# Kernel optimization log

Measured on AMD Instinct MI355X. Metric: run time of the kernel, lower is better.

## Reference

```python
"""Hybrid streaming-encoder residual block (Hymba-style parallel head groups).

One trunk layer (DEPTH = 1) followed by a final RMSNorm:
  h   = RMSNorm(x)
  P   = h @ w_in     single combined projection whose columns are partitioned into
                     [sb_q | sb_k | sb_v | ret_q | ret_k | ret_v | ret_gate]
  A   = stick-breaking attention on group 1 (16 heads x 128), strictly causal, no positions
  R   = chunkwise-recurrent multi-scale retention on group 2 (8 heads x 256), rotary q/k,
        per-head GroupNorm, swish output gate
  x   = x + concat(RMSNorm_g(A), R) @ w_out
  x   = x + relu(RMSNorm(x) @ w_up)^2 @ w_down
  out = RMSNorm(x)
Inputs: x (BATCH, SEQ, D_MODEL) float32 plus per-layer parameters stacked on a leading
DEPTH axis. Output: (BATCH, SEQ, D_MODEL).
"""
import jax, jax.numpy as jnp
from jax import lax

D_MODEL = 4096
BATCH = 2
SEQ = 8192
DEPTH = 1

CHUNK = 64
Q_BLOCK = 128
SB_HEADS = 16
SB_HEAD_DIM = 128
SB_WIDTH = SB_HEADS * SB_HEAD_DIM
RET_HEADS = 8
RET_HEAD_DIM = 256
RET_WIDTH = RET_HEADS * RET_HEAD_DIM
MIX_WIDTH = SB_WIDTH + RET_WIDTH
IN_WIDTH = 3 * SB_WIDTH + 4 * RET_WIDTH
D_FF = 4 * D_MODEL
ROPE_BASE = 10000.0
EPS = 1e-6


def rms_norm(x, g):
    xf = x.astype(jnp.float32)
    y = xf * lax.rsqrt(jnp.mean(xf * xf, axis=-1, keepdims=True) + EPS)
    return (y * g.astype(jnp.float32)).astype(x.dtype)


def to_heads(t, n_heads):
    b, s, w = t.shape
    return t.reshape(b, s, n_heads, w // n_heads).transpose(0, 2, 1, 3)


def from_heads(t):
    b, h, s, d = t.shape
    return t.transpose(0, 2, 1, 3).reshape(b, s, h * d)


def stick_breaking_attention(q, k, v):
    """q, k, v: (B, H, S, Dh). A[t,s] = beta[t,s] * prod_{s<j<t} (1 - beta[t,j]), s < t."""
    b, h, s, dh = q.shape
    scale = dh ** -0.5
    outs = []
    for start in range(0, s, Q_BLOCK):
        end = start + Q_BLOCK
        qb = q[:, :, start:end]
        kp = k[:, :, :end]
        vp = v[:, :, :end]
        z = jnp.einsum('bhqd,bhkd->bhqk', qb, kp).astype(jnp.float32) * scale
        t_pos = start + jnp.arange(Q_BLOCK)[:, None]
        s_pos = jnp.arange(end)[None, :]
        mask = s_pos < t_pos
        log_beta = jax.nn.log_sigmoid(z)
        log_one_minus = jnp.where(mask, log_beta - z, 0.0)
        tail = lax.cumsum(log_one_minus, axis=3, reverse=True) - log_one_minus
        a = jnp.where(mask, jnp.exp(log_beta + tail), 0.0)
        outs.append(jnp.einsum('bhqk,bhkd->bhqd', a.astype(vp.dtype), vp))
    return jnp.concatenate(outs, axis=2)


def rotary(x, pos):
    """x: (B, H, S, D) float32, pos: (S,) int32 absolute positions."""
    half = x.shape[-1] // 2
    inv_freq = ROPE_BASE ** (-jnp.arange(half, dtype=jnp.float32) / half)
    ang = pos.astype(jnp.float32)[:, None] * inv_freq[None, :]
    cos, sin = jnp.cos(ang), jnp.sin(ang)
    x1, x2 = x[..., :half], x[..., half:]
    return jnp.concatenate([x1 * cos - x2 * sin, x2 * cos + x1 * sin], axis=-1)


def retention_chunkwise(q, k, v):
    """Multi-scale retention, chunkwise-recurrent form. q, k: (B,H,S,Dk), v: (B,H,S,Dv), float32."""
    b, h, s, dk = q.shape
    dv = v.shape[-1]
    n = s // CHUNK
    log_gamma = jnp.log1p(-(2.0 ** (-5.0 - jnp.arange(h, dtype=jnp.float32))))
    idx = jnp.arange(CHUNK, dtype=jnp.float32)
    rel = idx[:, None] - idx[None, :]
    decay_mask = jnp.where(rel >= 0.0,
                           jnp.exp(log_gamma[:, None, None] * jnp.maximum(rel, 0.0)), 0.0)
    q_decay = jnp.exp(log_gamma[:, None] * (idx + 1.0))
    k_decay = jnp.exp(log_gamma[:, None] * (CHUNK - 1.0 - idx))
    chunk_decay = jnp.exp(log_gamma * CHUNK)

    qc = q.reshape(b, h, n, CHUNK, dk)
    kc = k.reshape(b, h, n, CHUNK, dk)
    vc = v.reshape(b, h, n, CHUNK, dv)
    scores = jnp.einsum('bhncd,bhnmd->bhncm', qc, kc) * decay_mask[None, :, None]
    inner = jnp.einsum('bhncm,bhnme->bhnce', scores, vc)

    def step(state, xs):
        q_i, k_i, v_i = xs
        cross = jnp.einsum('bhcd,bhde->bhce', q_i, state) * q_decay[None, :, :, None]
        state = state * chunk_decay[None, :, None, None] + jnp.einsum(
            'bhcd,bhce->bhde', k_i * k_decay[None, :, :, None], v_i)
        return state, cross

    xs = (jnp.moveaxis(qc, 2, 0), jnp.moveaxis(kc, 2, 0), jnp.moveaxis(vc, 2, 0))
    state0 = jnp.zeros((b, h, dk, dv), jnp.float32)
    _, cross = lax.scan(step, state0, xs)
    cross = jnp.moveaxis(cross, 0, 2)
    return (inner + cross).reshape(b, h, s, dv)


def head_group_norm(y, g):
    """Per-head layer normalisation of (B,H,S,D), then flatten heads and apply gain."""
    mu = jnp.mean(y, axis=-1, keepdims=True)
    yc = y - mu
    yn = yc * lax.rsqrt(jnp.mean(yc * yc, axis=-1, keepdims=True) + EPS)
    return from_heads(yn) * g.astype(jnp.float32)


def setup_inputs(seed: int = 0) -> dict:
    key = jax.random.key(seed)
    ks = jax.random.split(key, 10)
    f32 = jnp.float32

    def gain(k, n):
        return 1.0 + 0.02 * jax.random.normal(k, (DEPTH, n), f32)

    return {
        "x": jax.random.normal(ks[0], (BATCH, SEQ, D_MODEL), f32),
        "attn_norm_g": gain(ks[1], D_MODEL),
        "w_in": jax.random.normal(ks[2], (DEPTH, D_MODEL, IN_WIDTH), f32) * D_MODEL ** -0.5,
        "sb_norm_g": gain(ks[3], SB_WIDTH),
        "ret_norm_g": gain(ks[4], RET_WIDTH),
        "w_out": jax.random.normal(ks[5], (DEPTH, MIX_WIDTH, D_MODEL), f32) * MIX_WIDTH ** -0.5,
        "mlp_norm_g": gain(ks[6], D_MODEL),
        "w_up": jax.random.normal(ks[7], (DEPTH, D_MODEL, D_FF), f32) * D_MODEL ** -0.5,
        "w_down": jax.random.normal(ks[8], (DEPTH, D_FF, D_MODEL), f32) * D_FF ** -0.5,
        "final_norm_g": 1.0 + 0.02 * jax.random.normal(ks[9], (D_MODEL,), f32),
    }


def reference(x, attn_norm_g, w_in, sb_norm_g, ret_norm_g, w_out, mlp_norm_g, w_up, w_down,
              final_norm_g):
    s = x.shape[1]
    pos = jnp.arange(s, dtype=jnp.int32)
    for l in range(DEPTH):
        h = rms_norm(x, attn_norm_g[l])
        proj = h @ w_in[l]
        o = 0
        sb_q = proj[..., o:o + SB_WIDTH]; o += SB_WIDTH
        sb_k = proj[..., o:o + SB_WIDTH]; o += SB_WIDTH
        sb_v = proj[..., o:o + SB_WIDTH]; o += SB_WIDTH
        r_q = proj[..., o:o + RET_WIDTH]; o += RET_WIDTH
        r_k = proj[..., o:o + RET_WIDTH]; o += RET_WIDTH
        r_v = proj[..., o:o + RET_WIDTH]; o += RET_WIDTH
        r_g = proj[..., o:o + RET_WIDTH]

        sb = stick_breaking_attention(to_heads(sb_q, SB_HEADS), to_heads(sb_k, SB_HEADS),
                                      to_heads(sb_v, SB_HEADS))
        sb = rms_norm(from_heads(sb), sb_norm_g[l])

        rq = rotary(to_heads(r_q, RET_HEADS).astype(jnp.float32), pos)
        rk = rotary(to_heads(r_k, RET_HEADS).astype(jnp.float32), pos) * RET_HEAD_DIM ** -0.5
        rv = to_heads(r_v, RET_HEADS).astype(jnp.float32)
        ret = head_group_norm(retention_chunkwise(rq, rk, rv), ret_norm_g[l])
        ret = (jax.nn.silu(r_g.astype(jnp.float32)) * ret).astype(x.dtype)

        mixed = jnp.concatenate([sb.astype(x.dtype), ret], axis=-1)
        x = x + mixed @ w_out[l]

        h2 = rms_norm(x, mlp_norm_g[l])
        x = x + jnp.square(jax.nn.relu(h2 @ w_up[l])) @ w_down[l]
    return rms_norm(x, final_norm_g)
```

## Files before the change

### kernel.hip

```cpp
#include <hip/hip_runtime.h>
#include <cstdio>
#include <cstdint>

namespace pg8 {
#define PG8_LAS __attribute__((address_space(3)))
typedef unsigned short bf16_t;
typedef short bf16x8 __attribute__((ext_vector_type(8)));
typedef float f32x4 __attribute__((ext_vector_type(4)));
typedef unsigned u32x4 __attribute__((ext_vector_type(4)));
constexpr int BM = 256, BK = 64, HALF = 128, HTB = HALF * BK * 2, STAGE_BYTES = 8 * HTB, NXCD = 8, WGM = 8;

__host__ __device__ __forceinline__ int lds_byte(int r, int c) { const int st = (r >> 4) * 2 + (c >> 5), rr = r & 15, cc = c & 31, ob = rr * 64 + cc * 2; return st * 1024 + (ob ^ (((ob >> 9) & 1) << 5)); }
__host__ __device__ __forceinline__ void stage_rc(int b, int& R, int& C) { const int st = b / 1024, sb = b % 1024, swz = sb ^ (((sb >> 9) & 1) << 5); R = (st >> 1) * 16 + swz / 64; C = (st & 1) * 32 + (swz % 64) / 2; }
__host__ __device__ __forceinline__ int perm32(int rho) { const int n = rho >> 4, i = rho & 15; return 8 * (i >> 2) + 4 * n + (i & 3); }

struct Unit { int pm, pn; };
struct Gemm { const bf16_t* A; const bf16_t* Bt; int M, N, K; };

struct StaticOrder {
    int nM, nN, nwg, G, c, wgm;
    __host__ __device__ void init(int M, int N, int G_, int c_, int wgm_ = WGM) { nM = M / BM; nN = N / BM; nwg = nM * nN; G = G_; c = c_; wgm = wgm_; }
    __host__ __device__ bool next(int i, Unit& u) const {
        const long L = (long)i * G + c; if (L >= nwg) return false;
        int wgid = (int)L; { const int q = nwg / NXCD, r = nwg % NXCD, xcd = wgid % NXCD, off = wgid / NXCD; wgid = (xcd < r ? xcd * (q + 1) : r * (q + 1) + (xcd - r) * q) + off; }
// ... 113 lines not shown
    }
    PG8_WAIT_V(0);
    if constexpr (!ALIGN_EPI) { if (wr == 0) PG8_BAR; }
    PG8_BAR;
#undef PG8_SA
#undef PG8_SB
#undef PG8_STAGE
#undef PG8_LDA
#undef PG8_LDB
#undef PG8_MMA
#undef PG8_WAIT_V
#undef PG8_WAIT_L
#undef PG8_BAR
#undef PG8_SCHED
}
}

constexpr int NWAVES = 8;
#ifndef MK_N_LAUNCHES
#define MK_N_LAUNCHES 1
#endif
constexpr int PER_PHASE = 12;
constexpr int N_LAUNCHES = MK_N_LAUNCHES;
#ifndef WGM_P1
#define WGM_P1 8
#endif
#ifndef WGM_P6
#define WGM_P6 8
#endif
#ifndef WGM_P8
#define WGM_P8 8
#endif
#ifndef WGM_P9
#define WGM_P9 8
#endif
#ifndef GEMM_SP2
#define GEMM_SP2 true
#endif
#ifndef GEMM_ALIGN
#define GEMM_ALIGN true
#endif

constexpr int BATCH = 2, T = 8192, D = 4096, M = BATCH * T;
constexpr int SBH = 16, SBD = 128, RH = 8, RD = 256;
constexpr int NIN = 14336, FF = 16384;
constexpr int C_SBQ = 0, C_SBK = 2048, C_SBV = 4096, C_RQ = 6144, C_RK = 8192, C_RV = 10240, C_RG = 12288;
constexpr float EPS = 1e-6f;
constexpr float QSCALE = 0.12751743082459868f;

constexpr size_t MiB = 1u << 20;
constexpr size_t WS_CTL = 0, CTL_ZERO_BYTES = 1 * MiB;
constexpr size_t WS_XN = 1 * MiB;
constexpr size_t WS_WIN = 129 * MiB;
constexpr size_t WS_MIX = 129 * MiB;
constexpr size_t WS_MLP = 1 * MiB;
constexpr size_t WS_WOUT = 257 * MiB;
constexpr size_t WS_PROJ = 289 * MiB;
constexpr size_t WS_HID = 289 * MiB;
constexpr size_t WS_ROPE = 801 * MiB;
constexpr size_t WS_STATE = 809 * MiB;
constexpr size_t WS_ATT = 801 * MiB;
constexpr size_t WS_PART1 = 929 * MiB;
constexpr size_t WS_END = 935 * MiB;
constexpr int CW_TMO = 0, CW_CODE = 1, CW_BAR = 4096;

constexpr int RING_OFF = 0, RING_BYTES = 135168;
constexpr int LDSCTL_OFF = RING_BYTES, MISC_OFF = LDSCTL_OFF + 320;
constexpr int LDS_BYTES = 147456;

#define GAS __attribute__((address_space(1)))
#define LAS __attribute__((address_space(3)))
typedef unsigned short bf16;
typedef unsigned v4u __attribute__((ext_vector_type(4)));
typedef unsigned v2u __attribute__((ext_vector_type(2)));
typedef float f32x4 __attribute__((ext_vector_type(4)));
typedef GAS unsigned gu32;
#define RLX_AGENT __ATOMIC_RELAXED, __HIP_MEMORY_SCOPE_AGENT
#define LDS_WAIT() asm volatile("s_waitcnt lgkmcnt(0)" ::: "memory")
#define VM_WAIT() asm volatile("s_waitcnt vmcnt(0)" ::: "memory")
__device__ __forceinline__ unsigned f2bf(float f) { unsigned u = __builtin_bit_cast(unsigned, f); return (u + 0x7fffu + ((u >> 16) & 1u)) >> 16; }
__device__ __forceinline__ unsigned pk2(float lo, float hi) { return f2bf(lo) | (f2bf(hi) << 16); }
__device__ __forceinline__ float bf_lo(unsigned w) { return __builtin_bit_cast(float, w << 16); }
__device__ __forceinline__ float bf_hi(unsigned w) { return __builtin_bit_cast(float, w & 0xffff0000u); }

#define XB_TMO      128
#define XB_XCNT(j)  (256  + 64 * (j))
#define XB_XSUB(j)  (1280 + 64 * (j))
// ... 40 lines not shown
        unsigned nloc = b.st[0], nx = b.st[1];
        if (nloc == 0u) { xcd_barrier_complete(bar, b.x, nloc, nx); b.st[0] = nloc; b.st[1] = nx; }
        const unsigned old = xb_add(&bar[XB_XSUB(b.x)], 1u);
        const unsigned gen = old / nloc;
        if (old + 1u == (gen + 1u) * nloc) {
            __builtin_amdgcn_fence(__ATOMIC_RELEASE, "agent");
            asm volatile("s_waitcnt vmcnt(0)" ::: "memory");
            const unsigned og = xb_add(&bar[XB_TOP], 1u);
            const unsigned tg = og / nx;
            if (og + 1u == (tg + 1u) * nx) xb_add(&bar[XB_TOPGEN], 1u);
            else XB_SPIN(xb_ld(&bar[XB_TOPGEN]) == tg, bar);
            __builtin_amdgcn_fence(__ATOMIC_ACQUIRE, "agent");
            xb_add(&bar[XB_XGEN(b.x)], 1u);
            asm volatile("s_waitcnt vmcnt(0)" ::: "memory");
        } else {
            XB_SPIN(xb_ld(&bar[XB_XGEN(b.x)]) == gen, bar);
            __builtin_amdgcn_fence(__ATOMIC_ACQUIRE, "agent");
            asm volatile("s_waitcnt vmcnt(0)" ::: "memory");
        }
    }
    __syncthreads();
}

struct Frame {
    LAS unsigned char* lds;
    volatile LAS unsigned* MISC;
    gu32* ctl;
    int tid, lane, wave;
    int vcu, G;
    const float* x; float* out;
    const float *g_attn, *w_in, *g_sb, *g_ret, *w_out, *g_mlp, *w_up, *w_down, *g_fin;
    bf16 *XN, *WIN, *WOUT, *PROJ, *MIX, *WUP, *HID, *WDOWN, *ATT, *MLP;
    float *SBO, *ROPE, *UT, *PART1, *PARTSB, *RSTDX; bf16* ST;
};

__device__ __forceinline__ float wave_sum(float v) {
#pragma unroll
    for (int o = 1; o < 64; o <<= 1) v += __shfl_xor(v, o);
    return v;
}
__device__ __forceinline__ void p0_transpose_item(const float* W, int K, int N, bf16* WT, LAS float* scr, int item, int lane, const float* gk) {
    const int nblk = N / 32, kb = item / nblk, nb = item % nblk, k0 = 64 * kb, n0 = 32 * nb;
    float tv[32];
#pragma unroll
    for (int i = 0; i < 32; ++i) tv[i] = W[(size_t)(k0 + 2 * i + (lane >> 5)) * N + n0 + (lane & 31)];
    if (gk) {
#pragma unroll
        for (int i = 0; i < 32; ++i) tv[i] *= gk[k0 + 2 * i + (lane >> 5)];
    }
#pragma unroll
    for (int i = 0; i < 32; ++i) scr[(2 * i + (lane >> 5)) * 33 + (lane & 31)] = tv[i];
    LDS_WAIT(); asm volatile("" ::: "memory");
    const int c = lane & 7;
#pragma unroll
    for (int j = 0; j < 4; ++j) { const int n = (lane >> 3) + 8 * j; const LAS float* s = scr + (8 * c) * 33 + n;
        v4u o; o.x = pk2(s[0 * 33], s[1 * 33]); o.y = pk2(s[2 * 33], s[3 * 33]); o.z = pk2(s[4 * 33], s[5 * 33]); o.w = pk2(s[6 * 33], s[7 * 33]);
        *(GAS v4u*)(WT + (size_t)(n0 + n) * K + k0 + 8 * c) = o; }
    LDS_WAIT(); asm volatile("" ::: "memory");
}
__device__ __forceinline__ void transpose_matrix(Frame& F, const float* W, int K, int N, bf16* WT, const float* gk = nullptr, int gk_rows = 0) {
    LAS float* scr = (LAS float*)(F.lds + RING_OFF + F.wave * 16384);
    const int gw = F.vcu * NWAVES + F.wave, NGW = F.G * NWAVES;
    const int nitems = (K / 64) * (N / 32);
    for (int it = gw; it < nitems; it += NGW) p0_transpose_item(W, K, N, WT, scr, it, F.lane, (64 * (it / (N / 32)) < gk_rows) ? gk : nullptr);
}
template <int NJ, bool OUT_BF16>
__device__ __forceinline__ void rms_row(const float* xrow, const bf16* a1row, const bf16* a2row, const float* g, void* orow, int lane) {
    const GAS f32x4* xr = (const GAS f32x4*)xrow + lane;
    f32x4 v[NJ]; float s = 0.f;
#pragma unroll
    for (int j = 0; j < NJ; ++j) v[j] = xr[64 * j];
    if (a1row) {
        const GAS v2u* ar = (const GAS v2u*)a1row + lane;
#pragma unroll
        for (int j = 0; j < NJ; ++j) { const v2u w = ar[64 * j]; v[j] += (f32x4){bf_lo(w.x), bf_hi(w.x), bf_lo(w.y), bf_hi(w.y)}; }
    }
    if (a2row) {
        const GAS v2u* ar = (const GAS v2u*)a2row + lane;
#pragma unroll
        for (int j = 0; j < NJ; ++j) { const v2u w = ar[64 * j]; v[j] += (f32x4){bf_lo(w.x), bf_hi(w.x), bf_lo(w.y), bf_hi(w.y)}; }
    }
#pragma unroll
    for (int j = 0; j < NJ; ++j) s += (v[j].x * v[j].x + v[j].y * v[j].y) + (v[j].z * v[j].z + v[j].w * v[j].w);
    const float rstd = 1.0f / sqrtf(wave_sum(s) * (1.f / (256.f * NJ)) + EPS);
    const GAS f32x4* gr = (const GAS f32x4*)g + lane;
#pragma unroll
    for (int j = 0; j < NJ; ++j) { const f32x4 gg = gr[64 * j]; const f32x4 y = v[j] * rstd * gg;
// ... 122 lines not shown
                if (fq == 0) part[(size_t)row * 64 + u.pn * 4 + wc] = s; }
    }
};
struct EpiRelu2S {
    static constexpr bool PERM = true, AFTER_DRAIN = false;
    bf16* O; int ldc; const LAS float* tab;
    __device__ __forceinline__ void operator()(const pg8::f32x4 (&acc)[2][2][4][2], const pg8::Unit& u, int wr, int wc, int fr, int fq) const {
        const int row0 = u.pm * 256 + wr * 64 + fr, col0 = u.pn * 256 + wc * 32 + 8 * fq;
#pragma unroll
        for (int ai = 0; ai < 2; ++ai)
#pragma unroll
            for (int m = 0; m < 4; ++m) { bf16* rowp = O + (size_t)(row0 + ai * 128 + m * 16) * ldc + col0; const float rs = tab[ai * 128 + wr * 64 + m * 16 + fr];
#pragma unroll
                for (int bj = 0; bj < 2; ++bj) { f32x4 v0 = acc[ai][bj][m][0], v1 = acc[ai][bj][m][1];
#pragma unroll
                    for (int j = 0; j < 4; ++j) { const float a = fmaxf(v0[j], 0.f) * rs, b = fmaxf(v1[j], 0.f) * rs; v0[j] = a * a; v1[j] = b * b; }
                    v4u w; w.x = pg8::cvt_pk_bf16(v0[0], v0[1]); w.y = pg8::cvt_pk_bf16(v0[2], v0[3]); w.z = pg8::cvt_pk_bf16(v1[0], v1[1]); w.w = pg8::cvt_pk_bf16(v1[2], v1[3]);
                    *(v4u*)(rowp + bj * 128) = w; } }
    }
};

__device__ __forceinline__ void p0_prologue(Frame& F) {
    transpose_matrix(F, F.w_in, D, NIN, F.WIN, F.g_attn, D);
    transpose_matrix(F, F.w_out, D, D, F.WOUT, F.g_sb, 2048);
    transpose_matrix(F, F.w_up, D, FF, F.WUP, F.g_mlp, D);
    transpose_matrix(F, F.w_down, FF, D, F.WDOWN);
    const int gw = F.vcu * NWAVES + F.wave, NGW = F.G * NWAVES;
    for (int m = gw; m < M; m += NGW) cvt_row_rstd(F.x + (size_t)m * D, F.XN + (size_t)m * D, F.RSTDX + m, F.lane);
    for (int e = (F.vcu * NWAVES + F.wave) * 64 + F.lane; e < T * 128; e += NGW * 64) {
        const int pos = e >> 7, i = e & 127;
        const double inv = exp2(-(double)i * 0.10381025296523007);
        const double rev = (double)pos * inv * 0.15915494309189535;
        const float fr = (float)(rev - floor(rev));
        F.ROPE[e] = __builtin_amdgcn_cosf(fr); F.ROPE[(size_t)T * 128 + e] = __builtin_amdgcn_sinf(fr);
    }
}

namespace sba {
using bf16x8 = __attribute__((ext_vector_type(8))) short;
using s16x4  = __attribute__((ext_vector_type(4))) short;
using f32x16 = __attribute__((ext_vector_type(16))) float;
using u32x4  = __attribute__((ext_vector_type(4))) unsigned;
constexpr int DH = 128, KVBLK = 64, LDK = NIN;
constexpr int SHM_V = KVBLK * DH * 2, SHM_K = KVBLK * DH * 2;
#define SBA_KSWZ(row, colB) ((row) * 256 + ((colB) ^ (((row) & 7) << 4)))
#define SBA_SBAR() __builtin_amdgcn_sched_barrier(0)
__device__ __forceinline__ int crow(int r, int hi) { return (r & 3) + 8 * (r >> 2) + 4 * hi; }
__device__ __forceinline__ unsigned cvtpk(float lo, float hi) { unsigned r; asm volatile("v_cvt_pk_bf16_f32 %0, %1, %2" : "=v"(r) : "v"(lo), "v"(hi)); return r; }
__device__ __forceinline__ void qkt(f32x16& p0, f32x16& p1, const char* Ks, const char* Qs, int r32, int hi) {
// ... 89 lines not shown
    { const int al = __any(R != 0.f) ? 1 : 0; if (lane == 0) flags[wid] = al; } } while (0)
#define SBA_ALIVE(j) ({ int alive_ = 0; _Pragma("unroll") for (int w_ = 0; w_ < 8; ++w_) alive_ |= flags[w_]; flags = (volatile int*)(lds + LDSCTL_OFF + (((j) + 1) & 1) * 32); alive_; })
  const int NT = (q0 + 256) / KVBLK;
  float R = 1.f;
  SBA_SLOAD(A, (NT - 1) * KVBLK); SBA_SLOAD(B, (NT - 2) * KVBLK);
  __syncthreads();
#pragma unroll
  for (int d0 = 0; d0 < 8; ++d0) *reinterpret_cast<bf16x8*>(Qs + d0 * 1024) = qv[d0];
  SBA_SWRITE(A, 0); __syncthreads();
  for (int j = 0; j < NT; j += 2) {
    if (j + 2 < NT) SBA_SLOAD(A, (NT - 3 - j) * KVBLK);
    SBA_TILE(j, 0);
    SBA_SWRITE(B, 1);
    __syncthreads();
    if (!SBA_ALIVE(j)) break;
    if (j + 3 < NT) SBA_SLOAD(B, (NT - 4 - j) * KVBLK);
    SBA_TILE(j + 1, 1);
    if (j + 2 < NT) SBA_SWRITE(A, 0);
    __syncthreads();
    if (!SBA_ALIVE(j + 1)) break;
  }
#undef SBA_TILE
#undef SBA_ALIVE
  bf16* Ow = Oh + (size_t)qrow0 * D;
#pragma unroll
  for (int r = 0; r < 16; ++r) { const int orow = crow(r, hi);
    float s = (o[0][r] * o[0][r] + o[1][r] * o[1][r]) + (o[2][r] * o[2][r] + o[3][r] * o[3][r]);
#pragma unroll
    for (int d0 = 0; d0 < 4; ++d0) Ow[(size_t)orow * D + d0 * 32 + r32] = (bf16)f2bf(o[d0][r]);
    s += __shfl_xor(s, 1); s += __shfl_xor(s, 2); s += __shfl_xor(s, 4); s += __shfl_xor(s, 8); s += __shfl_xor(s, 16);
    if (r32 == 0) Ph[(size_t)(qrow0 + orow) * 16] = s; }
#undef SBA_SLOAD
#undef SBA_SWRITE
}
}

__device__ __forceinline__ void sb_fast_phase(Frame& F) {
  for (int p = blockIdx.x; p < 512; p += F.G) {
    const int bh = p >> 4, x = p & 15, b = bh >> 4, h = bh & 15;
    const bf16* base = F.PROJ + (size_t)b * T * NIN + h * SBD;
    bf16* Oh = F.MIX + (size_t)b * T * D + h * SBD; float* Ph = F.PARTSB + (size_t)b * T * 16 + h;
    sba::unit(base + C_SBQ, base + C_SBK, base + C_SBV, Oh, Ph, (31 - x) * 256, (char*)F.lds);
    sba::unit(base + C_SBQ, base + C_SBK, base + C_SBV, Oh, Ph, x * 256, (char*)F.lds);
  }
  __syncthreads();
}


namespace ret {
using sba::bf16x8; using sba::s16x4; using sba::f32x16; using sba::u32x4; using sba::crow; using sba::v_st; using sba::v_rd_base; using sba::v_rd_off; using sba::tr_read;
constexpr int IMG = 16384;
template <int D0, int KS> __device__ __forceinline__ bf16x8 tr_frag(int vb) {
  const s16x4 l = tr_read<v_rd_off(D0, KS, 0)>(vb), h = tr_read<v_rd_off(D0, KS, 1)>(vb);
  return (bf16x8){l[0], l[1], l[2], l[3], h[0], h[1], h[2], h[3]};
// ... 4 lines not shown
  for (int i = 0; i < 4; ++i) v[i] = *reinterpret_cast<const bf16x8*>(src + (size_t)(sr + 32 * (i & 1)) * pitch + (i >> 1) * 128 + sc);
}
template <bool VST> __device__ __forceinline__ void tile_write(const bf16x8 (&v)[4], char* dst, int tid) {
  const int sr = tid >> 4, sc = (tid & 15) * 8;
#pragma unroll
  for (int i = 0; i < 4; ++i) { const int row = sr + 32 * (i & 1); const int off = VST ? v_st(row, sc) : SBA_KSWZ(row, sc * 2);
    *reinterpret_cast<bf16x8*>(dst + (i >> 1) * IMG + off) = v[i]; }
}
template <int KS> __device__ __forceinline__ void passA_step(f32x16 (&acc)[2][4], int vbV, int vbK) {
  const bf16x8 a0 = tr_frag<0, KS>(vbV), a1 = tr_frag<1, KS>(vbV);
  const bf16x8 b0 = tr_frag<0, KS>(vbK), b1 = tr_frag<1, KS>(vbK), b2 = tr_frag<2, KS>(vbK), b3 = tr_frag<3, KS>(vbK);
  asm volatile("s_waitcnt lgkmcnt(0)" ::: "memory"); SBA_SBAR();
  acc[0][0] = __builtin_amdgcn_mfma_f32_32x32x16_bf16(a0, b0, acc[0][0], 0, 0, 0); acc[0][1] = __builtin_amdgcn_mfma_f32_32x32x16_bf16(a0, b1, acc[0][1], 0, 0, 0);
  acc[0][2] = __builtin_amdgcn_mfma_f32_32x32x16_bf16(a0, b2, acc[0][2], 0, 0, 0); acc[0][3] = __builtin_amdgcn_mfma_f32_32x32x16_bf16(a0, b3, acc[0][3], 0, 0, 0);
  acc[1][0] = __builtin_amdgcn_mfma_f32_32x32x16_bf16(a1, b0, acc[1][0], 0, 0, 0); acc[1][1] = __builtin_amdgcn_mfma_f32_32x32x16_bf16(a1, b1, acc[1][1], 0, 0, 0);
  acc[1][2] = __builtin_amdgcn_mfma_f32_32x32x16_bf16(a1, b2, acc[1][2], 0, 0, 0); acc[1][3] = __builtin_amdgcn_mfma_f32_32x32x16_bf16(a1, b3, acc[1][3], 0, 0, 0);
}
__device__ __forceinline__ void unitA(const bf16* __restrict__ Kc, const bf16* __restrict__ Vc, float* __restrict__ UT, char* lds) {
  int tid = threadIdx.x; asm volatile("" : "+v"(tid));
  const int wid = tid >> 6, lane = tid & 63, r32 = lane & 31, hi = lane >> 5, wr = wid >> 1, wc = wid & 1;
  f32x16 acc[2][4] = {};
  const int vbase = (int)(uintptr_t)lds + v_rd_base(lane);
  const int vbK = vbase + wc * IMG;
  const int vbV = vbase + 2 * IMG + (wr >> 1) * IMG + (wr & 1) * 1024;
  bf16x8 kr[4], vr[4];
  tile_load(kr, Kc, NIN, tid); tile_load(vr, Vc, NIN, tid);
  __syncthreads();
  tile_write<true>(kr, lds, tid); tile_write<true>(vr, lds + 2 * IMG, tid);
  __syncthreads();
#pragma unroll
  for (int tt = 0; tt < 4; ++tt) {
    if (tt < 3) { tile_load(kr, Kc + (size_t)(tt + 1) * 64 * NIN, NIN, tid); tile_load(vr, Vc + (size_t)(tt + 1) * 64 * NIN, NIN, tid); }
    passA_step<0>(acc, vbV, vbK); passA_step<1>(acc, vbV, vbK); passA_step<2>(acc, vbV, vbK); passA_step<3>(acc, vbV, vbK);
    if (tt < 3) { __syncthreads(); tile_write<true>(kr, lds, tid); tile_write<true>(vr, lds + 2 * IMG, tid); __syncthreads(); }
  }
#pragma unroll
  for (int a = 0; a < 2; ++a)
#pragma unroll
    for (int bb = 0; bb < 4; ++bb)
#pragma unroll
      for (int r = 0; r < 16; ++r) UT[(size_t)(64 * wr + 32 * a + crow(r, hi)) * 256 + 128 * wc + 32 * bb + r32] = acc[a][bb][r];
}
constexpr int KP = 528, KPAD_BYTES = 64 * KP;
__device__ __forceinline__ void rows_load(bf16x8 (&v)[4], const bf16* __restrict__ src, size_t pitch, int tid) {
  const int sr = tid >> 5, sc = (tid & 31) * 8;
#pragma unroll
  for (int i = 0; i < 4; ++i) v[i] = *reinterpret_cast<const bf16x8*>(src + (size_t)(sr + 16 * i) * pitch + sc);
}
__device__ __forceinline__ void rows_write(const bf16x8 (&v)[4], char* dst, int tid) {
  const int sr = tid >> 5, sc = (tid & 31) * 8;
#pragma unroll
  for (int i = 0; i < 4; ++i) *reinterpret_cast<bf16x8*>(dst + (sr + 16 * i) * KP + sc * 2) = v[i];
}
__device__ __forceinline__ void qkt256(f32x16& p0, f32x16& p1, const char* Kl, const char* Qs) {
  p0 = f32x16{}; p1 = f32x16{};
#pragma unroll
  for (int ks = 0; ks < 16; ++ks) {
    const bf16x8 b0 = *reinterpret_cast<const bf16x8*>(Kl + ks * 32);
// ... 129 lines not shown
    const size_t tok0 = (size_t)b * T + (size_t)c * 256;
    const bf16* base = F.PROJ + tok0 * NIN + h * RD;
    const bf16* ST = F.ST + (size_t)u * 65536;
    bf16* Mc = F.MIX + tok0 * D + 2048 + h * RD;
    ret::unitC(base + C_RQ, base + C_RK, base + C_RV, base + C_RG, ST, c != 0, F.g_ret + h * RD, Mc, 0, (char*)F.lds);
    ret::unitC(base + C_RQ, base + C_RK, base + C_RV, base + C_RG, ST, c != 0, F.g_ret + h * RD, Mc, 128, (char*)F.lds);
  }
  __syncthreads();
}

struct Args { const float* in[10]; float* out; unsigned char* ws; int ph_lo, ph_hi, li, pad; };
__global__ void __launch_bounds__(NWAVES * 64, 2) hymba_fwd(Args args) {
    extern __shared__ __attribute__((aligned(16))) unsigned char lds[];
    Frame F;
    F.lds = (LAS unsigned char*)lds;
    F.MISC = (volatile LAS unsigned*)(F.lds + MISC_OFF);
    F.tid = threadIdx.x; F.lane = F.tid & 63; F.wave = __builtin_amdgcn_readfirstlane(F.tid >> 6);
    F.G = gridDim.x; { const int bx = blockIdx.x; F.vcu = (F.G % 8 == 0) ? (bx % 8) * (F.G / 8) + bx / 8 : bx; }
    unsigned char* ws = args.ws;
    F.ctl = (gu32*)(ws + WS_CTL);
    F.x = args.in[0]; F.g_attn = args.in[1]; F.w_in = args.in[2]; F.g_sb = args.in[3]; F.g_ret = args.in[4]; F.w_out = args.in[5];
    F.g_mlp = args.in[6]; F.w_up = args.in[7]; F.w_down = args.in[8]; F.g_fin = args.in[9]; F.out = args.out;
    F.XN = (bf16*)(ws + WS_XN); F.WIN = (bf16*)(ws + WS_WIN); F.WOUT = (bf16*)(ws + WS_WOUT); F.PROJ = (bf16*)(ws + WS_PROJ); F.MIX = (bf16*)(ws + WS_MIX);
    F.WUP = (bf16*)args.out; F.HID = (bf16*)(ws + WS_HID); F.WDOWN = (bf16*)args.out + (size_t)FF * D;
    F.SBO = (float*)(ws + WS_XN); F.ROPE = (float*)(ws + WS_ROPE); F.UT = (float*)(ws + WS_WIN); F.ST = (bf16*)(ws + WS_STATE); F.ATT = (bf16*)(ws + WS_ATT); F.MLP = (bf16*)(ws + WS_MLP); F.PART1 = (float*)(ws + WS_PART1); F.PARTSB = (float*)(ws + WS_PART1 + 4 * MiB); F.RSTDX = (float*)(ws + WS_PART1 + 5 * MiB);
    for (int u = F.tid; u < (LDS_BYTES - LDSCTL_OFF) / 4; u += NWAVES * 64) ((LAS unsigned*)(F.lds + LDSCTL_OFF))[u] = 0u;
    __syncthreads();
    XcdBarrier bar; bar.bar = (unsigned*)(F.ctl + CW_BAR); bar.x = 0; bar.st = nullptr;
    if (N_LAUNCHES != PER_PHASE) bar = xcd_barrier_post((unsigned*)(F.ctl + CW_BAR) + args.li * XCD_BAR_WORDS, F.MISC + 8);
#define GRID_BAR(seam) do { if (N_LAUNCHES == PER_PHASE) { if (F.tid == 0) __hip_atomic_store(F.ctl + CW_TMO, 0xBADBA0u | (unsigned)(seam), RLX_AGENT); } \
    else { xcd_barrier(bar); } } while (0)
    const int lo = args.ph_lo, hi = args.ph_hi;
#define IN(k) (lo <= (k) && (k) < hi)
#define BOTH(k) (IN(k) && IN((k) + 1))
    const int gw = F.vcu * NWAVES + F.wave, NGW = F.G * NWAVES;

    if (IN(0)) { p0_prologue(F); if (BOTH(0)) GRID_BAR(0); }
    if (IN(1)) {
        pg8::Gemm g{F.XN, F.WIN, M, NIN, D}; pg8::StaticOrder S; S.init(M, NIN, F.G, (int)blockIdx.x, WGM_P1);
        LAS float* tabx = (LAS float*)(F.lds + LDSCTL_OFF + 1024);
        { pg8::Unit u0, ui_; bool okpm = S.next(0, u0); for (int i = 1; S.next(i, ui_); ++i) okpm = okpm && (ui_.pm == u0.pm);
          if (F.tid < 256) tabx[F.tid] = okpm ? F.RSTDX[(size_t)u0.pm * 256 + F.tid] : __builtin_nanf("");
          __syncthreads(); }
        EpiProj E{F.PROJ, F.ROPE, tabx};
        pg8::gemm_phase<EpiProj, pg8::StaticOrder, GEMM_ALIGN, GEMM_SP2>(F.lds + RING_OFF, g, S, E);
        if (BOTH(1)) GRID_BAR(1);
    }
    if (IN(2)) { ret_passA_phase(F); if (BOTH(2)) GRID_BAR(2); }
    if (IN(3)) { ret_scan_phase(F); if (BOTH(3)) GRID_BAR(3); }
    if (IN(4)) { sb_fast_phase(F); ret_passC_phase(F); if (BOTH(4)) GRID_BAR(4); }
    if (IN(5)) { }
    if (IN(6)) {
        pg8::Gemm g{F.MIX, F.WOUT, M, D, D}; pg8::StaticOrder S; S.init(M, D, F.G, (int)blockIdx.x, WGM_P6);
        EpiX1 E{F.XN, F.ATT, F.PART1, D};
        LAS float* tabsb = (LAS float*)(F.lds + LDSCTL_OFF + 3072);
        { pg8::Unit u0, ui_; bool okpm = S.next(0, u0); for (int i = 1; S.next(i, ui_); ++i) okpm = okpm && (ui_.pm == u0.pm);
          const int row = F.tid >> 1, half = F.tid & 1;
          const GAS f32x4* pp = (const GAS f32x4*)(F.PARTSB + ((size_t)u0.pm * 256 + row) * 16 + half * 8);
          const f32x4 t0 = pp[0], t1 = pp[1]; float s = ((t0.x + t0.y) + (t0.z + t0.w)) + ((t1.x + t1.y) + (t1.z + t1.w));
          s += __shfl_xor(s, 1);
          if (half == 0) tabsb[row] = okpm ? 1.0f / sqrtf(s * (1.f / 2048.f) + EPS) : __builtin_nanf("");
          __syncthreads(); }
        ScaleRowsAt KH{2048 / 64, tabsb};
        pg8::gemm_phase<EpiX1, pg8::StaticOrder, GEMM_ALIGN, GEMM_SP2, ScaleRowsAt>(F.lds + RING_OFF, g, S, E, KH);
        if (BOTH(6)) GRID_BAR(6);
    }
    if (IN(7)) { }
    if (IN(8)) {
        pg8::Gemm g{F.ATT, F.WUP, M, FF, D}; pg8::StaticOrder S; S.init(M, FF, F.G, (int)blockIdx.x, WGM_P8);
        LAS float* tab = (LAS float*)(F.lds + LDSCTL_OFF + 2048);
        { pg8::Unit u0, ui_; bool okpm = S.next(0, u0); for (int i = 1; S.next(i, ui_); ++i) okpm = okpm && (ui_.pm == u0.pm);
          const int row = F.tid >> 1, half = F.tid & 1;
          const GAS f32x4* pp = (const GAS f32x4*)(F.PART1 + ((size_t)u0.pm * 256 + row) * 64 + half * 32);
          float s = 0.f;
#pragma unroll
          for (int j = 0; j < 8; ++j) { const f32x4 t = pp[j]; s += (t.x + t.y) + (t.z + t.w); }
          s += __shfl_xor(s, 1);
          if (half == 0) tab[row] = okpm ? 1.0f / sqrtf(s * (1.f / 4096.f) + EPS) : __builtin_nanf("");
          __syncthreads(); }
        EpiRelu2S E{F.HID, FF, tab};
        pg8::gemm_phase<EpiRelu2S, pg8::StaticOrder, GEMM_ALIGN, GEMM_SP2>(F.lds + RING_OFF, g, S, E);
        if (BOTH(8)) GRID_BAR(8);
    }
    if (IN(9)) { }
    if (IN(10)) {
        pg8::Gemm g{F.HID, F.WDOWN, M, D, FF}; pg8::StaticOrder S; S.init(M, D, F.G, (int)blockIdx.x, WGM_P9);
        EpiBf16 E{F.MLP, D};
        pg8::gemm_phase<EpiBf16, pg8::StaticOrder, GEMM_ALIGN, GEMM_SP2>(F.lds + RING_OFF, g, S, E);
        if (BOTH(10)) GRID_BAR(10);
    }
    if (IN(11)) {
        for (int m = gw; m < M; m += NGW) rms_row_bb(F.ATT + (size_t)m * D, F.MLP + (size_t)m * D, F.g_fin, F.out + (size_t)m * D, F.lane);

    }
#undef IN
#undef BOTH
}

extern "C" void kernel_launch(void* const* d_in, const int* in_sizes, int n_in, void* d_out, int out_size, void* d_ws, size_t ws_size, hipStream_t stream) {
    static int grid = 0;
    if (grid == 0) {
        if (n_in != 10 || in_sizes[0] != M * D || out_size != M * D || ws_size < WS_END) { fprintf(stderr, "kernel_launch: shape/workspace mismatch (ws %zu, need %zu)\n", ws_size, (size_t)WS_END); grid = -1; return; }
        int dev = 0, cus = 0, per_cu = 0;
        if (hipGetDevice(&dev) != hipSuccess || hipDeviceGetAttribute(&cus, hipDeviceAttributeMultiprocessorCount, dev) != hipSuccess) { grid = -1; return; }
        if (hipFuncSetAttribute((const void*)hymba_fwd, hipFuncAttributeMaxDynamicSharedMemorySize, LDS_BYTES) != hipSuccess) { fprintf(stderr, "kernel_launch: hipFuncSetAttribute failed\n"); grid = -1; return; }
        if (hipOccupancyMaxActiveBlocksPerMultiprocessor(&per_cu, (const void*)hymba_fwd, NWAVES * 64, LDS_BYTES) != hipSuccess || per_cu < 1)
            fprintf(stderr, "kernel_launch: occupancy query reports %d workgroups per CU\n", per_cu);
        (void)hipGetLastError();
        grid = cus;
    }
    if (grid < 0) return;
    if (hipMemsetAsync((char*)d_ws + WS_CTL, 0, CTL_ZERO_BYTES, stream) != hipSuccess) return;
    Args a{};
    for (int i = 0; i < 10; ++i) a.in[i] = (const float*)d_in[i];
// ... 14 lines not shown
```

Baseline: 6.045 ms.

## Defer weight transposes into later phases, group-based tail barrier, restage attention stores

The w_out, w_up and w_down fp32-to-bf16 transposes move out of the prologue. Each is now drained through an atomic work queue right after the preceding phase, so the conversion fills load-imbalance slack before a grid barrier. The transpose loop is double-buffered with nontemporal loads. The final grid barrier before the output RMSNorm is replaced by per-group counters, so row groups start once their GEMM blocks finish. Stick-breaking output is staged through LDS for 16-byte coalesced stores, and retention passA loads two K/V tiles per step. WDOWN moves to the MIX workspace region, which risks aliasing if that buffer is still live.

```diff
diff --git a/kernel.hip b/kernel.hip
--- a/kernel.hip
+++ b/kernel.hip
@@ -159,6 +159,18 @@
 #endif
 constexpr int PER_PHASE = 12;
 constexpr int N_LAUNCHES = MK_N_LAUNCHES;
+#ifndef DEFER_OUT
+#define DEFER_OUT 1
+#endif
+#ifndef GROUP_TAIL
+#define GROUP_TAIL 1
+#endif
+#ifndef DEFER_DOWN
+#define DEFER_DOWN 1
+#endif
+#ifndef DEFER_UP
+#define DEFER_UP 1
+#endif
 #ifndef WGM_P1
 #define WGM_P1 8
 #endif
@@ -199,7 +211,7 @@
 constexpr size_t WS_ATT = 801 * MiB;
 constexpr size_t WS_PART1 = 929 * MiB;
 constexpr size_t WS_END = 935 * MiB;
-constexpr int CW_TMO = 0, CW_CODE = 1, CW_BAR = 4096;
+constexpr int CW_TMO = 0, CW_CODE = 1, CW_BAR = 4096, CW_QUP = 32768, CW_QDN = 32832, CW_GRP = 33024, CW_ROWQ = 33792, CW_QOUT = 32896;
 
 constexpr int RING_OFF = 0, RING_BYTES = 135168;
 constexpr int LDSCTL_OFF = RING_BYTES, MISC_OFF = LDSCTL_OFF + 320;
@@ -286,6 +298,25 @@
     __syncthreads();
 }
 
+__device__ __forceinline__ void group_arrive(unsigned* ctr) {
+    asm volatile("s_waitcnt vmcnt(0)" ::: "memory");
+    __syncthreads();
+    if (threadIdx.x == 0) {
+        __builtin_amdgcn_s_waitcnt(0);
+        __builtin_amdgcn_fence(__ATOMIC_RELEASE, "agent");
+        asm volatile("s_waitcnt vmcnt(0)" ::: "memory");
+        (void)xb_add(ctr, 1u);
+    }
+}
+__device__ __forceinline__ void group_wait(unsigned* bar, unsigned* ctr, unsigned expect) {
+    if (threadIdx.x == 0) {
+        XB_SPIN(xb_ld(ctr) < expect, bar);
+        __builtin_amdgcn_fence(__ATOMIC_ACQUIRE, "agent");
+        asm volatile("s_waitcnt vmcnt(0)" ::: "memory");
+    }
+    __syncthreads();
+}
+
 struct Frame {
     LAS unsigned char* lds;
     volatile LAS unsigned* MISC;
@@ -322,11 +353,56 @@
         *(GAS v4u*)(WT + (size_t)(n0 + n) * K + k0 + 8 * c) = o; }
     LDS_WAIT(); asm volatile("" ::: "memory");
 }
+__device__ __forceinline__ void tr_load(float (&tv)[32], const float* W, int N, int item, int lane) {
+    const int nblk = N / 32, kb = item / nblk, nb = item % nblk, k0 = 64 * kb, n0 = 32 * nb;
+#pragma unroll
+    for (int i = 0; i < 32; ++i) tv[i] = __builtin_nontemporal_load(&W[(size_t)(k0 + 2 * i + (lane >> 5)) * N + n0 + (lane & 31)]);
+}
+__device__ __forceinline__ void tr_flush(float (&tv)[32], int K, int N, bf16* WT, LAS float* scr, int item, int lane, const float* gk) {
+    const int nblk = N / 32, kb = item / nblk, nb = item % nblk, k0 = 64 * kb, n0 = 32 * nb;
+    if (gk) {
+#pragma unroll
+        for (int i = 0; i < 32; ++i) tv[i] *= gk[k0 + 2 * i + (lane >> 5)];
+    }
+#pragma unroll
+    for (int i = 0; i < 32; ++i) scr[(2 * i + (lane >> 5)) * 33 + (lane & 31)] = tv[i];
+    LDS_WAIT(); asm volatile("" ::: "memory");
+    const int c = lane & 7;
+#pragma unroll
+    for (int j = 0; j < 4; ++j) { const int n = (lane >> 3) + 8 * j; const LAS float* s = scr + (8 * c) * 33 + n;
+        v4u o; o.x = pk2(s[0 * 33], s[1 * 33]); o.y = pk2(s[2 * 33], s[3 * 33]); o.z = pk2(s[4 * 33], s[5 * 33]); o.w = pk2(s[6 * 33], s[7 * 33]);
+        *(GAS v4u*)(WT + (size_t)(n0 + n) * K + k0 + 8 * c) = o; }
+    LDS_WAIT(); asm volatile("" ::: "memory");
+}
+__device__ __forceinline__ void transpose_items(const float* W, int K, int N, bf16* WT, LAS float* scr, int start, int step, int count, int lane, const float* gk, int gk_rows) {
+    if (count <= 0) return;
+    float ta[32], tb[32];
+    const int nblk = N / 32;
+    tr_load(ta, W, N, start, lane);
+    for (int j = 0; j < count; j += 2) {
+        const int i0 = start + j * step, i1 = i0 + step, i2 = i1 + step;
+        if (j + 1 < count) tr_load(tb, W, N, i1, lane);
+        tr_flush(ta, K, N, WT, scr, i0, lane, (64 * (i0 / nblk) < gk_rows) ? gk : nullptr);
+        if (j + 2 < count) tr_load(ta, W, N, i2, lane);
+        if (j + 1 < count) tr_flush(tb, K, N, WT, scr, i1, lane, (64 * (i1 / nblk) < gk_rows) ? gk : nullptr);
+    }
+}
 __device__ __forceinline__ void transpose_matrix(Frame& F, const float* W, int K, int N, bf16* WT, const float* gk = nullptr, int gk_rows = 0) {
     LAS float* scr = (LAS float*)(F.lds + RING_OFF + F.wave * 16384);
     const int gw = F.vcu * NWAVES + F.wave, NGW = F.G * NWAVES;
     const int nitems = (K / 64) * (N / 32);
-    for (int it = gw; it < nitems; it += NGW) p0_transpose_item(W, K, N, WT, scr, it, F.lane, (64 * (it / (N / 32)) < gk_rows) ? gk : nullptr);
+    transpose_items(W, K, N, WT, scr, gw, NGW, (nitems - gw + NGW - 1) / NGW, F.lane, gk, gk_rows);
+}
+__device__ __forceinline__ void drain_transposes(Frame& F, unsigned* ctr, const float* W, int K, int N, bf16* WT, const float* gk, int gk_rows = 1 << 30) {
+    LAS float* scr = (LAS float*)(F.lds + RING_OFF + F.wave * 16384);
+    const int nitems = (K / 64) * (N / 32);
+    for (;;) {
+        unsigned base = 0u;
+        if (F.lane == 0) base = __hip_atomic_fetch_add(ctr, 8u, __ATOMIC_RELAXED, __HIP_MEMORY_SCOPE_AGENT);
+        base = (unsigned)__builtin_amdgcn_readfirstlane((int)base);
+        if (base >= (unsigned)nitems) break;
+        { const int cnt = (nitems - (int)base) < 8 ? (nitems - (int)base) : 8; transpose_items(W, K, N, WT, scr, (int)base, 1, cnt, F.lane, gk, gk_rows); }
+    }
 }
 template <int NJ, bool OUT_BF16>
 __device__ __forceinline__ void rms_row(const float* xrow, const bf16* a1row, const bf16* a2row, const float* g, void* orow, int lane) {
@@ -495,9 +571,9 @@
 
 __device__ __forceinline__ void p0_prologue(Frame& F) {
     transpose_matrix(F, F.w_in, D, NIN, F.WIN, F.g_attn, D);
-    transpose_matrix(F, F.w_out, D, D, F.WOUT, F.g_sb, 2048);
-    transpose_matrix(F, F.w_up, D, FF, F.WUP, F.g_mlp, D);
-    transpose_matrix(F, F.w_down, FF, D, F.WDOWN);
+    if (!DEFER_OUT) transpose_matrix(F, F.w_out, D, D, F.WOUT, F.g_sb, 2048);
+    if (!DEFER_UP) transpose_matrix(F, F.w_up, D, FF, F.WUP, F.g_mlp, D);
+    if (!DEFER_DOWN) transpose_matrix(F, F.w_down, FF, D, F.WDOWN);
     const int gw = F.vcu * NWAVES + F.wave, NGW = F.G * NWAVES;
     for (int m = gw; m < M; m += NGW) cvt_row_rstd(F.x + (size_t)m * D, F.XN + (size_t)m * D, F.RSTDX + m, F.lane);
     for (int e = (F.vcu * NWAVES + F.wave) * 64 + F.lane; e < T * 128; e += NGW * 64) {
@@ -633,14 +709,21 @@
   }
 #undef SBA_TILE
 #undef SBA_ALIVE
-  bf16* Ow = Oh + (size_t)qrow0 * D;
-#pragma unroll
-  for (int r = 0; r < 16; ++r) { const int orow = crow(r, hi);
-    float s = (o[0][r] * o[0][r] + o[1][r] * o[1][r]) + (o[2][r] * o[2][r] + o[3][r] * o[3][r]);
-#pragma unroll
-    for (int d0 = 0; d0 < 4; ++d0) Ow[(size_t)orow * D + d0 * 32 + r32] = (bf16)f2bf(o[d0][r]);
-    s += __shfl_xor(s, 1); s += __shfl_xor(s, 2); s += __shfl_xor(s, 4); s += __shfl_xor(s, 8); s += __shfl_xor(s, 16);
-    if (r32 == 0) Ph[(size_t)(qrow0 + orow) * 16] = s; }
+  { LAS unsigned char* slab = (LAS unsigned char*)lds + 2 * SHM_V + 2 * SHM_K + wid * 8192;
+#pragma unroll
+    for (int r = 0; r < 16; ++r) { const int orow = crow(r, hi);
+      float s = (o[0][r] * o[0][r] + o[1][r] * o[1][r]) + (o[2][r] * o[2][r] + o[3][r] * o[3][r]);
+#pragma unroll
+      for (int d0 = 0; d0 < 4; ++d0) *(LAS unsigned short*)(slab + orow * 256 + (d0 * 32 + r32) * 2) = (unsigned short)f2bf(o[d0][r]);
+      s += __shfl_xor(s, 1); s += __shfl_xor(s, 2); s += __shfl_xor(s, 4); s += __shfl_xor(s, 8); s += __shfl_xor(s, 16);
+      if (r32 == 0) Ph[(size_t)(qrow0 + orow) * 16] = s; }
+    asm volatile("s_waitcnt lgkmcnt(0)" ::: "memory");
+    bf16* Ow = Oh + (size_t)qrow0 * D;
+#pragma unroll
+    for (int i = 0; i < 8; ++i) { const int row = 4 * i + (lane >> 4), ch = lane & 15;
+      const u32x4 v = *(const LAS u32x4*)(slab + row * 256 + ch * 16);
+      *(u32x4*)(Ow + (size_t)row * D + ch * 8) = v; }
+  }
 #undef SBA_SLOAD
 #undef SBA_SWRITE
 }
@@ -691,18 +774,20 @@
   f32x16 acc[2][4] = {};
   const int vbase = (int)(uintptr_t)lds + v_rd_base(lane);
   const int vbK = vbase + wc * IMG;
-  const int vbV = vbase + 2 * IMG + (wr >> 1) * IMG + (wr & 1) * 1024;
-  bf16x8 kr[4], vr[4];
-  tile_load(kr, Kc, NIN, tid); tile_load(vr, Vc, NIN, tid);
+  const int vbV = vbase + 4 * IMG + (wr >> 1) * IMG + (wr & 1) * 1024;
+  bf16x8 k0r[4], v0r[4], k1r[4], v1r[4];
+  tile_load(k0r, Kc, NIN, tid); tile_load(v0r, Vc, NIN, tid); tile_load(k1r, Kc + (size_t)64 * NIN, NIN, tid); tile_load(v1r, Vc + (size_t)64 * NIN, NIN, tid);
   __syncthreads();
-  tile_write<true>(kr, lds, tid); tile_write<true>(vr, lds + 2 * IMG, tid);
+  tile_write<true>(k0r, lds, tid); tile_write<true>(v0r, lds + 4 * IMG, tid); tile_write<true>(k1r, lds + 2 * IMG, tid); tile_write<true>(v1r, lds + 6 * IMG, tid);
   __syncthreads();
-#pragma unroll
-  for (int tt = 0; tt < 4; ++tt) {
-    if (tt < 3) { tile_load(kr, Kc + (size_t)(tt + 1) * 64 * NIN, NIN, tid); tile_load(vr, Vc + (size_t)(tt + 1) * 64 * NIN, NIN, tid); }
-    passA_step<0>(acc, vbV, vbK); passA_step<1>(acc, vbV, vbK); passA_step<2>(acc, vbV, vbK); passA_step<3>(acc, vbV, vbK);
-    if (tt < 3) { __syncthreads(); tile_write<true>(kr, lds, tid); tile_write<true>(vr, lds + 2 * IMG, tid); __syncthreads(); }
-  }
+  tile_load(k0r, Kc + (size_t)128 * NIN, NIN, tid); tile_load(v0r, Vc + (size_t)128 * NIN, NIN, tid); tile_load(k1r, Kc + (size_t)192 * NIN, NIN, tid); tile_load(v1r, Vc + (size_t)192 * NIN, NIN, tid);
+  passA_step<0>(acc, vbV, vbK); passA_step<1>(acc, vbV, vbK); passA_step<2>(acc, vbV, vbK); passA_step<3>(acc, vbV, vbK);
+  passA_step<0>(acc, vbV + 2 * IMG, vbK + 2 * IMG); passA_step<1>(acc, vbV + 2 * IMG, vbK + 2 * IMG); passA_step<2>(acc, vbV + 2 * IMG, vbK + 2 * IMG); passA_step<3>(acc, vbV + 2 * IMG, vbK + 2 * IMG);
+  __syncthreads();
+  tile_write<true>(k0r, lds, tid); tile_write<true>(v0r, lds + 4 * IMG, tid); tile_write<true>(k1r, lds + 2 * IMG, tid); tile_write<true>(v1r, lds + 6 * IMG, tid);
+  __syncthreads();
+  passA_step<0>(acc, vbV, vbK); passA_step<1>(acc, vbV, vbK); passA_step<2>(acc, vbV, vbK); passA_step<3>(acc, vbV, vbK);
+  passA_step<0>(acc, vbV + 2 * IMG, vbK + 2 * IMG); passA_step<1>(acc, vbV + 2 * IMG, vbK + 2 * IMG); passA_step<2>(acc, vbV + 2 * IMG, vbK + 2 * IMG); passA_step<3>(acc, vbV + 2 * IMG, vbK + 2 * IMG);
 #pragma unroll
   for (int a = 0; a < 2; ++a)
 #pragma unroll
@@ -878,7 +963,7 @@
     F.x = args.in[0]; F.g_attn = args.in[1]; F.w_in = args.in[2]; F.g_sb = args.in[3]; F.g_ret = args.in[4]; F.w_out = args.in[5];
     F.g_mlp = args.in[6]; F.w_up = args.in[7]; F.w_down = args.in[8]; F.g_fin = args.in[9]; F.out = args.out;
     F.XN = (bf16*)(ws + WS_XN); F.WIN = (bf16*)(ws + WS_WIN); F.WOUT = (bf16*)(ws + WS_WOUT); F.PROJ = (bf16*)(ws + WS_PROJ); F.MIX = (bf16*)(ws + WS_MIX);
-    F.WUP = (bf16*)args.out; F.HID = (bf16*)(ws + WS_HID); F.WDOWN = (bf16*)args.out + (size_t)FF * D;
+    F.WUP = (bf16*)args.out; F.HID = (bf16*)(ws + WS_HID); F.WDOWN = GROUP_TAIL ? (bf16*)(ws + WS_MIX) : (bf16*)args.out + (size_t)FF * D;
     F.SBO = (float*)(ws + WS_XN); F.ROPE = (float*)(ws + WS_ROPE); F.UT = (float*)(ws + WS_WIN); F.ST = (bf16*)(ws + WS_STATE); F.ATT = (bf16*)(ws + WS_ATT); F.MLP = (bf16*)(ws + WS_MLP); F.PART1 = (float*)(ws + WS_PART1); F.PARTSB = (float*)(ws + WS_PART1 + 4 * MiB); F.RSTDX = (float*)(ws + WS_PART1 + 5 * MiB);
     for (int u = F.tid; u < (LDS_BYTES - LDSCTL_OFF) / 4; u += NWAVES * 64) ((LAS unsigned*)(F.lds + LDSCTL_OFF))[u] = 0u;
     __syncthreads();
@@ -904,7 +989,9 @@
     }
     if (IN(2)) { ret_passA_phase(F); if (BOTH(2)) GRID_BAR(2); }
     if (IN(3)) { ret_scan_phase(F); if (BOTH(3)) GRID_BAR(3); }
-    if (IN(4)) { sb_fast_phase(F); ret_passC_phase(F); if (BOTH(4)) GRID_BAR(4); }
+    if (IN(4)) { sb_fast_phase(F); ret_passC_phase(F);
+        if (DEFER_OUT) drain_transposes(F, (unsigned*)(F.ctl + CW_QOUT), F.w_out, D, D, F.WOUT, F.g_sb, 2048);
+        if (BOTH(4)) GRID_BAR(4); }
     if (IN(5)) { }
     if (IN(6)) {
         pg8::Gemm g{F.MIX, F.WOUT, M, D, D}; pg8::StaticOrder S; S.init(M, D, F.G, (int)blockIdx.x, WGM_P6);
@@ -919,6 +1006,7 @@
           __syncthreads(); }
         ScaleRowsAt KH{2048 / 64, tabsb};
         pg8::gemm_phase<EpiX1, pg8::StaticOrder, GEMM_ALIGN, GEMM_SP2, ScaleRowsAt>(F.lds + RING_OFF, g, S, E, KH);
+        if (DEFER_UP) drain_transposes(F, (unsigned*)(F.ctl + CW_QUP), F.w_up, D, FF, F.WUP, F.g_mlp);
         if (BOTH(6)) GRID_BAR(6);
     }
     if (IN(7)) { }
@@ -936,6 +1024,7 @@
           __syncthreads(); }
         EpiRelu2S E{F.HID, FF, tab};
         pg8::gemm_phase<EpiRelu2S, pg8::StaticOrder, GEMM_ALIGN, GEMM_SP2>(F.lds + RING_OFF, g, S, E);
+        if (DEFER_DOWN) drain_transposes(F, (unsigned*)(F.ctl + CW_QDN), F.w_down, FF, D, F.WDOWN, nullptr);
         if (BOTH(8)) GRID_BAR(8);
     }
     if (IN(9)) { }
@@ -943,9 +1032,28 @@
         pg8::Gemm g{F.HID, F.WDOWN, M, D, FF}; pg8::StaticOrder S; S.init(M, D, F.G, (int)blockIdx.x, WGM_P9);
         EpiBf16 E{F.MLP, D};
         pg8::gemm_phase<EpiBf16, pg8::StaticOrder, GEMM_ALIGN, GEMM_SP2>(F.lds + RING_OFF, g, S, E);
-        if (BOTH(10)) GRID_BAR(10);
+        if (BOTH(10)) {
+            if (GROUP_TAIL && N_LAUNCHES != PER_PHASE && (F.G % 8) == 0) {
+                group_arrive((unsigned*)(F.ctl + CW_GRP + 64 * (blockIdx.x % 8u)));
+            } else GRID_BAR(10);
+        }
     }
     if (IN(11)) {
+        if (GROUP_TAIL && N_LAUNCHES != PER_PHASE && (F.G % 8) == 0 && IN(10)) {
+            for (int k = 0; k < 8; ++k) {
+                const int g = (int)((blockIdx.x + (unsigned)k) % 8u);
+                group_wait((unsigned*)(F.ctl + CW_BAR), (unsigned*)(F.ctl + CW_GRP + 64 * g), (unsigned)(F.G / 8));
+                unsigned* rq = (unsigned*)(F.ctl + CW_ROWQ + 64 * g);
+                for (;;) {
+                    unsigned base = 0u;
+                    if (F.lane == 0) base = __hip_atomic_fetch_add(rq, 2u, __ATOMIC_RELAXED, __HIP_MEMORY_SCOPE_AGENT);
+                    base = (unsigned)__builtin_amdgcn_readfirstlane((int)base);
+                    if (base >= 2048u) break;
+                    for (int r = (int)base; r < (int)base + 2; ++r) { const int m = 2048 * g + r;
+                        rms_row_bb(F.ATT + (size_t)m * D, F.MLP + (size_t)m * D, F.g_fin, F.out + (size_t)m * D, F.lane); }
+                }
+            }
+        } else
         for (int m = gw; m < M; m += NGW) rms_row_bb(F.ATT + (size_t)m * D, F.MLP + (size_t)m * D, F.g_fin, F.out + (size_t)m * D, F.lane);
 
     }
```

Measured after the change: 6.006 ms, median of 3. Within noise of the previous version (-0.7%).
